# Performance work log

Hardware: AMD Instinct MI355X
Metric: run time of the kernel (lower is better)

## Reference

```python
import math, functools
import jax, jax.numpy as jnp
from jax import lax

D_MODEL = 1024
BATCH = 16
SEQ = 2048
DEPTH = 2
DEC_BATCH = 16
DEC_SEQ = 16
PAST_LEN = 2048

CHUNK = 64
HEAD_DIM = 64
N_MIXERS = 2
A_HEADS = 16
A_LEFT_CHUNKS = 8
A_REL_CLIP = 128
B_Q_HEADS = 16
B_KV_HEADS = 4
B_WINDOW = 128
B_LEFT_CHUNKS = B_WINDOW // CHUNK
D_FF = 2816
ROPE_THETA = 10000.0
LN_EPS = 1e-5
DEEPNORM_ALPHA = (2.0 * DEPTH) ** 0.25
DEEPNORM_BETA = (8.0 * DEPTH) ** -0.25
N_A_LAYERS = (DEPTH + 1) // 2
N_B_LAYERS = DEPTH // 2


def _layer_norm(x, g, b):
    xf = x.astype(jnp.float32)
    mu = jnp.mean(xf, axis=-1, keepdims=True)
    var = jnp.mean(jnp.square(xf - mu), axis=-1, keepdims=True)
    y = (xf - mu) * lax.rsqrt(var + LN_EPS) * g.astype(jnp.float32) + b.astype(jnp.float32)
    return y.astype(x.dtype)


def _post_norm(x, sub, g, b):
    return _layer_norm(DEEPNORM_ALPHA * x + sub, g, b)


def _swiglu(x, w_in, w_down):
    gate, up = jnp.split(x @ w_in, 2, axis=-1)
    return (jax.nn.silu(gate) * up) @ w_down


def _rope(x, pos):
    half = HEAD_DIM // 2
    inv = ROPE_THETA ** (-jnp.arange(half, dtype=jnp.float32) / half)
    ang = pos.astype(jnp.float32)[:, None] * inv[None, :]
    cos = jnp.cos(ang)[None, :, None, :]
    sin = jnp.sin(ang)[None, :, None, :]
    xf = x.astype(jnp.float32)
    x1, x2 = xf[..., :half], xf[..., half:]
    return jnp.concatenate([x1 * cos - x2 * sin, x2 * cos + x1 * sin], axis=-1).astype(x.dtype)


def _split_qkv(h, hq, hkv):
    bsz, t, _ = h.shape
    q, k, v = jnp.split(h, [hq * HEAD_DIM, (hq + hkv) * HEAD_DIM], axis=-1)
    return (q.reshape(bsz, t, hq, HEAD_DIM), k.reshape(bsz, t, hkv, HEAD_DIM),
            v.reshape(bsz, t, hkv, HEAD_DIM))


def _rel_bias(table, q_off, k_off):
    rel = jnp.clip(q_off[:, None] - k_off[None, :], -A_REL_CLIP, A_REL_CLIP) + A_REL_CLIP
    return table.astype(jnp.float32)[:, rel][:, None]


def _attend(q, k, v, valid, bias, sinks):
    s = jnp.einsum("bqhgd,bkhd->bhgqk", q, k, preferred_element_type=jnp.float32) * (HEAD_DIM ** -0.5)
    if bias is not None:
        s = s + bias
    if valid is not None:
        s = jnp.where(valid, s, -jnp.inf)
    if sinks is None:
        p = jax.nn.softmax(s, axis=-1)
    else:
        sk = sinks.astype(jnp.float32)[None, :, :, None, None]
        m = jnp.maximum(jnp.max(s, axis=-1, keepdims=True), sk)
        e = jnp.exp(s - m)
        p = e / (jnp.sum(e, axis=-1, keepdims=True) + jnp.exp(sk - m))
    return jnp.einsum("bhgqk,bkhd->bqhgd", p.astype(v.dtype), v)


def _band_attention(q, k, v, n_left, bias, sinks):
    bsz, s_len, hkv, g, hd = q.shape
    n_chunks = s_len // CHUNK
    pad = n_left * CHUNK
    band = pad + CHUNK
    kp = jnp.pad(k, ((0, 0), (pad, 0), (0, 0), (0, 0)))
    vp = jnp.pad(v, ((0, 0), (pad, 0), (0, 0), (0, 0)))
    qc = jnp.moveaxis(q.reshape(bsz, n_chunks, CHUNK, hkv, g, hd), 1, 0)
    offs = jnp.arange(band) - pad

    def one_chunk(args):
        c, qb = args
        start = c * CHUNK
        kb = lax.dynamic_slice_in_dim(kp, start, band, axis=1)
        vb = lax.dynamic_slice_in_dim(vp, start, band, axis=1)
        valid = (start + offs >= 0)[None, :]
        return _attend(qb, kb, vb, valid, bias, sinks)

    out = lax.map(one_chunk, (jnp.arange(n_chunks), qc))
    return jnp.moveaxis(out, 0, 1).reshape(bsz, s_len, hkv * g * hd)


def _mixer_a_prompt(x, w_qkv, w_o, table):
    bsz, s_len, _ = x.shape
    q, k, v = _split_qkv(x @ w_qkv, A_HEADS, A_HEADS)
    pad = A_LEFT_CHUNKS * CHUNK
    bias = _rel_bias(table, jnp.arange(CHUNK), jnp.arange(pad + CHUNK) - pad)
    o = _band_attention(q.reshape(bsz, s_len, A_HEADS, 1, HEAD_DIM), k, v, A_LEFT_CHUNKS, bias, None)
    keep = min(pad, s_len)
    return o @ w_o, k[:, s_len - keep:], v[:, s_len - keep:]


def _mixer_a_step(x, w_qkv, w_o, table, k_cache, v_cache):
    bsz, t, _ = x.shape
    q, k, v = _split_qkv(x @ w_qkv, A_HEADS, A_HEADS)
    lc = k_cache.shape[1]
    kk = jnp.concatenate([k_cache, k], axis=1)
    vv = jnp.concatenate([v_cache, v], axis=1)
    bias = _rel_bias(table, jnp.arange(t), jnp.arange(lc + t) - lc)
    o = _attend(q.reshape(bsz, t, A_HEADS, 1, HEAD_DIM), kk, vv, None, bias, None)
    return o.reshape(bsz, t, A_HEADS * HEAD_DIM) @ w_o, k, v


def _mixer_b_prompt(x, w_qkv, w_o, sinks):
    bsz, s_len, _ = x.shape
    q, k, v = _split_qkv(x @ w_qkv, B_Q_HEADS, B_KV_HEADS)
    pos = jnp.arange(s_len)
    q, k = _rope(q, pos), _rope(k, pos)
    g = B_Q_HEADS // B_KV_HEADS
    o = _band_attention(q.reshape(bsz, s_len, B_KV_HEADS, g, HEAD_DIM), k, v, B_LEFT_CHUNKS,
                        None, sinks.reshape(B_KV_HEADS, g))
    keep = min(B_WINDOW, s_len)
    return o @ w_o, k[:, s_len - keep:], v[:, s_len - keep:]


def _mixer_b_step(x, w_qkv, w_o, sinks, k_cache, v_cache):
    bsz, t, _ = x.shape
    q, k, v = _split_qkv(x @ w_qkv, B_Q_HEADS, B_KV_HEADS)
    pos = PAST_LEN + jnp.arange(t)
    q, k = _rope(q, pos), _rope(k, pos)
    g = B_Q_HEADS // B_KV_HEADS
    kk = jnp.concatenate([k_cache, k], axis=1)
    vv = jnp.concatenate([v_cache, v], axis=1)
    o = _attend(q.reshape(bsz, t, B_KV_HEADS, g, HEAD_DIM), kk, vv, None, None,
                sinks.reshape(B_KV_HEADS, g))
    return o.reshape(bsz, t, B_Q_HEADS * HEAD_DIM) @ w_o, k, v


def _macaron_layer(x, i, mixer, ln_g, ln_b, w_ffn_in, w_ffn_down):
    x = _post_norm(x, 0.5 * _swiglu(x, w_ffn_in[i, 0], w_ffn_down[i, 0]), ln_g[i, 0], ln_b[i, 0])
    m, k_new, v_new = mixer(x)
    x = _post_norm(x, m, ln_g[i, 1], ln_b[i, 1])
    x = _post_norm(x, 0.5 * _swiglu(x, w_ffn_in[i, 1], w_ffn_down[i, 1]), ln_g[i, 2], ln_b[i, 2])
    return x, k_new, v_new


def setup_inputs(seed: int = 0) -> dict:
    key = jax.random.key(seed)
    ks = jax.random.split(key, 16)
    f32 = jnp.float32

    def nrm(k, shape, scale):
        return scale * jax.random.normal(k, shape, f32)

    la = min(A_LEFT_CHUNKS * CHUNK, PAST_LEN)
    lb = min(B_WINDOW, PAST_LEN)
    qkv_b_cols = (B_Q_HEADS + 2 * B_KV_HEADS) * HEAD_DIM
    return {
        "x_prompt": nrm(ks[0], (BATCH, SEQ, D_MODEL), 1.0),
        "x_sample": nrm(ks[1], (DEC_BATCH, DEC_SEQ, D_MODEL), 1.0),
        "cache_a_k": nrm(ks[2], (N_A_LAYERS, DEC_BATCH, la, A_HEADS, HEAD_DIM), 1.0),
        "cache_a_v": nrm(ks[3], (N_A_LAYERS, DEC_BATCH, la, A_HEADS, HEAD_DIM), 1.0),
        "cache_b_k": nrm(ks[4], (N_B_LAYERS, DEC_BATCH, lb, B_KV_HEADS, HEAD_DIM), 1.0),
        "cache_b_v": nrm(ks[5], (N_B_LAYERS, DEC_BATCH, lb, B_KV_HEADS, HEAD_DIM), 1.0),
        "ln_g": 1.0 + nrm(ks[6], (DEPTH, 3, D_MODEL), 0.02),
        "ln_b": nrm(ks[7], (DEPTH, 3, D_MODEL), 0.02),
        "w_ffn_in": nrm(ks[8], (DEPTH, 2, D_MODEL, 2 * D_FF), D_MODEL ** -0.5),
        "w_ffn_down": nrm(ks[9], (DEPTH, 2, D_FF, D_MODEL), DEEPNORM_BETA * D_FF ** -0.5),
        "w_qkv_a": nrm(ks[10], (N_A_LAYERS, D_MODEL, 3 * A_HEADS * HEAD_DIM), D_MODEL ** -0.5),
        "w_o_a": nrm(ks[11], (N_A_LAYERS, A_HEADS * HEAD_DIM, D_MODEL),
                     DEEPNORM_BETA * (A_HEADS * HEAD_DIM) ** -0.5),
        "rel_bias_a": nrm(ks[12], (N_A_LAYERS, A_HEADS, 2 * A_REL_CLIP + 1), 0.5),
        "w_qkv_b": nrm(ks[13], (N_B_LAYERS, D_MODEL, qkv_b_cols), D_MODEL ** -0.5),
        "w_o_b": nrm(ks[14], (N_B_LAYERS, B_Q_HEADS * HEAD_DIM, D_MODEL),
                     DEEPNORM_BETA * (B_Q_HEADS * HEAD_DIM) ** -0.5),
        "sinks_b": nrm(ks[15], (N_B_LAYERS, B_Q_HEADS), 1.0),
    }


def reference(x_prompt, x_sample, cache_a_k, cache_a_v, cache_b_k, cache_b_v,
              ln_g, ln_b, w_ffn_in, w_ffn_down, w_qkv_a, w_o_a, rel_bias_a,
              w_qkv_b, w_o_b, sinks_b):
    xp, xs = x_prompt, x_sample
    ak_p, av_p, bk_p, bv_p = [], [], [], []
    ak_s, av_s, bk_s, bv_s = [], [], [], []
    for i in range(DEPTH):
        j = i // N_MIXERS
        if i % N_MIXERS == 0:
            mix_p = functools.partial(_mixer_a_prompt, w_qkv=w_qkv_a[j], w_o=w_o_a[j], table=rel_bias_a[j])
            mix_s = functools.partial(_mixer_a_step, w_qkv=w_qkv_a[j], w_o=w_o_a[j], table=rel_bias_a[j],
                                      k_cache=cache_a_k[j], v_cache=cache_a_v[j])
        else:
            mix_p = functools.partial(_mixer_b_prompt, w_qkv=w_qkv_b[j], w_o=w_o_b[j], sinks=sinks_b[j])
            mix_s = functools.partial(_mixer_b_step, w_qkv=w_qkv_b[j], w_o=w_o_b[j], sinks=sinks_b[j],
                                      k_cache=cache_b_k[j], v_cache=cache_b_v[j])
        xp, kp_new, vp_new = _macaron_layer(xp, i, mix_p, ln_g, ln_b, w_ffn_in, w_ffn_down)
        xs, ks_new, vs_new = _macaron_layer(xs, i, mix_s, ln_g, ln_b, w_ffn_in, w_ffn_down)
        if i % N_MIXERS == 0:
            ak_p.append(kp_new); av_p.append(vp_new); ak_s.append(ks_new); av_s.append(vs_new)
        else:
            bk_p.append(kp_new); bv_p.append(vp_new); bk_s.append(ks_new); bv_s.append(vs_new)
    return (xp, xs,
            jnp.stack(ak_p), jnp.stack(av_p), jnp.stack(bk_p), jnp.stack(bv_p),
            jnp.stack(ak_s), jnp.stack(av_s), jnp.stack(bk_s), jnp.stack(bv_s))
```

## Files before the change

### kernel.hip

```cpp
#include <hip/hip_runtime.h>
#include <hip/hip_cooperative_groups.h>
#include <cstdio>
#include <cstdint>
namespace cg = cooperative_groups;
namespace pg8 {
#define PG8_LAS __attribute__((address_space(3)))
typedef unsigned short bf16_t;
typedef short bf16x8 __attribute__((ext_vector_type(8)));
typedef float f32x4 __attribute__((ext_vector_type(4)));
typedef unsigned u32x4 __attribute__((ext_vector_type(4)));
constexpr int BM = 256, BK = 64, HALF = 128, HTB = HALF * BK * 2  , STAGE_BYTES = 8 * HTB, NXCD = 8, WGM = 8;

__host__ __device__ __forceinline__ int lds_byte(int r, int c) { const int st = (r >> 4) * 2 + (c >> 5), rr = r & 15, cc = c & 31, ob = rr * 64 + cc * 2; return st * 1024 + (ob ^ (((ob >> 9) & 1) << 5)); }
__host__ __device__ __forceinline__ void stage_rc(int b, int& R, int& C) { const int st = b / 1024, sb = b % 1024, swz = sb ^ (((sb >> 9) & 1) << 5); R = (st >> 1) * 16 + swz / 64; C = (st & 1) * 32 + (swz % 64) / 2; }
__host__ __device__ __forceinline__ int perm32(int rho) { const int n = rho >> 4, i = rho & 15; return 8 * (i >> 2) + 4 * n + (i & 3); }

struct Unit { int pm, pn; };
struct Gemm { const bf16_t* A; const bf16_t* Bt; int M, N, K; };

struct StaticOrder {
    int nM, nN, nwg, G, c;
    __host__ __device__ void init(int M, int N, int G_, int c_) { nM = M / BM; nN = N / BM; nwg = nM * nN; G = G_; c = c_; }
    __host__ __device__ bool next(int i, Unit& u) const {
        const long L = (long)i * G + c; if (L >= nwg) return false;
// ... 80 lines not shown
            } else {
            PG8_LDB(B0, 0, 0); PG8_SCHED; PG8_LDA(At, 0, 0); PG8_STAGE(PG8_SA(1, 1), a1 + hstep, voffA);
            PG8_WAIT_L(8); PG8_BAR; PG8_WAIT_L(0); PG8_MMA(0, 0, At, B0); PG8_BAR; PG8_SCHED;
            PG8_LDB(B1, 0, 1); PG8_STAGE(PG8_SB(0, 0), b2, voffB);
            PG8_BAR; PG8_WAIT_L(0); PG8_MMA(0, 1, At, B1); PG8_BAR;
            PG8_LDA(At, 0, 1); PG8_STAGE(PG8_SA(0, 0), a2, voffA);
            PG8_BAR; PG8_WAIT_L(0); PG8_MMA(1, 0, At, B0); PG8_BAR; PG8_SCHED;
            PG8_STAGE(PG8_SB(0, 1), b2 + hstep, voffB);
            PG8_WAIT_V(6); PG8_BAR; PG8_MMA(1, 1, At, B1); PG8_BAR;
            PG8_LDB(B0, 1, 0); PG8_SCHED; PG8_LDA(At, 1, 0); PG8_STAGE(PG8_SA(0, 1), a2 + hstep, voffA);
            PG8_WAIT_L(8); PG8_BAR; PG8_WAIT_L(0); PG8_MMA(0, 0, At, B0); PG8_BAR; PG8_SCHED;
            PG8_LDB(B1, 1, 1); PG8_STAGE(PG8_SB(1, 0), b3, voffB);
            PG8_BAR; PG8_WAIT_L(0); PG8_MMA(0, 1, At, B1); PG8_BAR;
            PG8_LDA(At, 1, 1); PG8_STAGE(PG8_SA(1, 0), a3, voffA);
            PG8_BAR; PG8_WAIT_L(0); PG8_MMA(1, 0, At, B0); PG8_BAR; PG8_SCHED;
            PG8_STAGE(PG8_SB(1, 1), b3 + hstep, voffB);
            PG8_WAIT_V(6); PG8_BAR; PG8_MMA(1, 1, At, B1); PG8_BAR;
            }
        }
        if constexpr (ALIGN_EPI) { if (wr == 0) PG8_BAR; }
        if constexpr (!Epi::AFTER_DRAIN) { E(acc, cur, wr, wc, fr, fq); S.done(cur); }
        if (!has_next) break;
#pragma unroll
        for (int a = 0; a < 2; ++a)
#pragma unroll
            for (int b = 0; b < 2; ++b)
#pragma unroll
                for (int m = 0; m < 4; ++m)
#pragma unroll
                    for (int n = 0; n < 2; ++n) acc[a][b][m][n] = (f32x4){0.f, 0.f, 0.f, 0.f};
        cur = nxt; cA = nA; cB = nB; ++ui;
        if constexpr (ALIGN_EPI) { if (wr == 1) PG8_BAR; }
    }
    PG8_WAIT_V(0);
    if constexpr (!ALIGN_EPI) { if (wr == 0) PG8_BAR; }
    PG8_BAR;
    if constexpr (Epi::AFTER_DRAIN) { E.fused(acc, cur, wr, wc, fr, fq, lds, wid, lane); S.done(cur); }
#undef PG8_SA
#undef PG8_SB
#undef PG8_STAGE
#undef PG8_LDA
#undef PG8_LDB
#undef PG8_MMA
#undef PG8_WAIT_V
#undef PG8_WAIT_L
#undef PG8_BAR
#undef PG8_SCHED
}
}
constexpr int DM = 1024, FF = 2816, MP = 32768, MS = 256, MT = MP + MS, SEQ = 2048;
constexpr float ALPHA = 1.4142135623730951f;
constexpr float LOG2E = 1.4426950408889634f;
typedef pg8::bf16_t bf16_t;
typedef pg8::bf16x8 bf16x8;
typedef pg8::f32x4 f32x4;
typedef pg8::u32x4 u32x4;
typedef float f32x2v __attribute__((ext_vector_type(2)));
typedef float f32x16 __attribute__((ext_vector_type(16)));
typedef unsigned u32x2 __attribute__((ext_vector_type(2)));
#define LAS __attribute__((address_space(3)))

constexpr size_t MiB = 1u << 20;
constexpr size_t WS_WIN = 1 * MiB;
constexpr size_t WS_WDN = 45 * MiB;
constexpr size_t WS_WQKVA = 67 * MiB;
constexpr size_t WS_WOA = 73 * MiB;
constexpr size_t WS_WQKVB = 75 * MiB;
constexpr size_t WS_WOB = 78 * MiB;
constexpr size_t WS_MISC = 80 * MiB;
constexpr size_t WS_STA = 82 * MiB;
constexpr size_t WS_STB = 87 * MiB;
constexpr size_t WS_ZB = 92 * MiB;
constexpr size_t WS_KSA = 157 * MiB;
constexpr size_t WS_VTSA = 174 * MiB;
constexpr size_t WS_KSB = 191 * MiB;
constexpr size_t WS_VTSB = 193 * MiB;
constexpr size_t WS_BIG = 195 * MiB;
constexpr size_t BIG_K = (size_t)MT * DM * 2, BIG_VT = BIG_K + (size_t)MP * DM * 2;
constexpr size_t WS_END = 388 * MiB;
constexpr int MC_WIN = 0;
constexpr int MC_QKVA = 4 * 2 * 5632;
constexpr int MC_QKVB = MC_QKVA + 2 * 3072;
constexpr int MC_ROPE = MC_QKVB + 2 * 1536;
constexpr int LDS_BYTES = 131072;
struct Args { const float* in[16]; float* out; unsigned char* ws; int ph_lo, ph_hi; };
typedef const __attribute__((address_space(4))) Args* ArgsP;
__device__ __forceinline__ ArgsP get_args() { ArgsP p = (ArgsP)__builtin_amdgcn_kernarg_segment_ptr(); asm volatile("" : "+s"(p)); return p; }
constexpr size_t OUT_YP = 0, OUT_YS = (size_t)MP * DM, OUT_AKP = OUT_YS + (size_t)MS * DM, OUT_AVP = OUT_AKP + (size_t)16 * 512 * 1024, OUT_BKP = OUT_AVP + (size_t)16 * 512 * 1024,
                 OUT_BVP = OUT_BKP + (size_t)16 * 128 * 256, OUT_AKS = OUT_BVP + (size_t)16 * 128 * 256, OUT_AVS = OUT_AKS + (size_t)16 * 16 * 1024, OUT_BKS = OUT_AVS + (size_t)16 * 16 * 1024,
                 OUT_BVS = OUT_BKS + (size_t)16 * 16 * 256, OUT_END = OUT_BVS + (size_t)16 * 16 * 256;


__device__ __forceinline__ unsigned f2bf(float f) { unsigned u = __builtin_bit_cast(unsigned, f); return (u + 0x7fffu + ((u >> 16) & 1u)) >> 16; }
__device__ __forceinline__ unsigned pk2(float lo, float hi) { return f2bf(lo) | (f2bf(hi) << 16); }
__device__ __forceinline__ float bfround(float f) { return __builtin_bit_cast(float, f2bf(f) << 16); }
__device__ __forceinline__ u32x2 pk4(f32x4 v) { u32x2 r; r.x = pg8::cvt_pk_bf16(v[0], v[1]); r.y = pg8::cvt_pk_bf16(v[2], v[3]); return r; }
__device__ __forceinline__ float wave_sum(float v) {
#pragma unroll
    for (int o = 1; o < 64; o <<= 1) v += __shfl_xor(v, o);
    return v;
}

namespace pg8 {
__device__ __forceinline__ void row_mean_rstd(const float* st, int row, int fq, float& mean, float& rstd) {
    const f32x4* p = (const f32x4*)(st + (unsigned)row * 32 + 8 * fq);
    const f32x4 a = p[0], b = p[1];
    float s = (a[0] + a[2]) + (b[0] + b[2]), q = (a[1] + a[3]) + (b[1] + b[3]);
    s += __shfl_xor(s, 16); s += __shfl_xor(s, 32); q += __shfl_xor(q, 16); q += __shfl_xor(q, 32);
    mean = s * (1.0f / 1024.0f);
    const float var = fmaxf(q * (1.0f / 1024.0f) - mean * mean, 0.f);
    rstd = 1.0f / sqrtf(var + 1e-5f);
}

#define PG8_EPI_WALK() \
    __device__ __forceinline__ void operator()(const f32x4 (&acc)[2][2][4][2], const Unit& u, int wr, int wc, int fr, int fq) const { \
        const Ctx cx = ctx(); \
        _Pragma("unroll") for (int ai = 0; ai < 2; ++ai) _Pragma("unroll") for (int m = 0; m < 4; ++m) { \
            const int row = u.pm * 256 + ai * 128 + wr * 64 + m * 16 + fr; \
            const f32x4 v[2][2] = {{acc[ai][0][m][0], acc[ai][0][m][1]}, {acc[ai][1][m][0], acc[ai][1][m][1]}}; \
            row_op(cx, u.pm, u.pn, wc, row, fq, v); } }

struct EpiSwiglu {
    static constexpr bool PERM = false, AFTER_DRAIN = false;
    int w, cnt;
    struct Ctx { bf16_t* H; const float* st; const float* c1; const float* c2; };
    __device__ __forceinline__ Ctx ctx() const {
        unsigned char* wsp = get_args()->ws; Ctx c;
        c.H = (bf16_t*)(wsp + WS_BIG); c.st = cnt == 0 ? nullptr : (const float*)(wsp + ((cnt & 1) ? WS_STA : WS_STB));
        c.c1 = (const float*)(wsp + WS_MISC) + MC_WIN + w * 2 * 5632; c.c2 = c.c1 + 5632; return c; }
    __device__ __forceinline__ void row_op(const Ctx& cx, int pm, int pn, int wc, int row, int fq, const f32x4 (&v)[2][2]) const {
        const int sb0 = pn * 256 + wc * 32 + 4 * fq, ff0 = pn * 128 + wc * 16 + 4 * fq;
        const bool fold = (cx.st != nullptr);
        float mean = 0.f, rstd = 1.f;
        if (fold) row_mean_rstd(cx.st, row, fq, mean, rstd);
#pragma unroll
        for (int bj = 0; bj < 2; ++bj) {
            f32x4 g = v[bj][0], up = v[bj][1];
            if (fold) {
                const f32x4 c1g = *(const f32x4*)(cx.c1 + sb0 + bj * 128), c1u = *(const f32x4*)(cx.c1 + sb0 + bj * 128 + 16);
                const f32x4 c2g = *(const f32x4*)(cx.c2 + sb0 + bj * 128), c2u = *(const f32x4*)(cx.c2 + sb0 + bj * 128 + 16);
                g = (g - mean * c1g) * rstd + c2g; up = (up - mean * c1u) * rstd + c2u;
            }
            f32x4 hv;
#pragma unroll
            for (int j = 0; j < 4; ++j) hv[j] = g[j] * __builtin_amdgcn_rcpf(1.0f + __expf(-g[j])) * up[j];
            *(u32x2*)(cx.H + (unsigned)row * FF + ff0 + bj * 64) = pk4(hv);
        }
    }
    PG8_EPI_WALK()
};

struct EpiResid {
    static constexpr bool PERM = false, AFTER_DRAIN = false;
    int cnt; float cs;
    struct Ctx { float* Z; const float* xp; const float* xs; const float* stp; const float* g; const float* b; float* stn; bf16_t* Zb; };
    __device__ __forceinline__ Ctx ctx() const {
        unsigned char* wsp = get_args()->ws; Ctx c;
        c.Z = get_args()->out; c.xp = get_args()->in[0]; c.xs = get_args()->in[1];
        c.stp = cnt == 0 ? nullptr : (const float*)(wsp + ((cnt & 1) ? WS_STA : WS_STB)); c.stn = (float*)(wsp + ((cnt & 1) ? WS_STB : WS_STA));
        const int lni = cnt > 0 ? cnt - 1 : 0;
        c.g = get_args()->in[6] + lni * DM; c.b = get_args()->in[7] + lni * DM; c.Zb = (bf16_t*)(wsp + WS_ZB); return c; }
    __device__ __forceinline__ void row_op(const Ctx& cx, int pm, int pn, int wc, int row, int fq, const f32x4 (&v)[2][2]) const {
        const int col0 = pn * 256 + wc * 32 + 4 * fq;
        const bool first = (cx.stp == nullptr);
        float mean = 0.f, rstd = 1.f;
        if (!first) row_mean_rstd(cx.stp, row, fq, mean, rstd);
        const float* src = first ? (pm < 128 ? cx.xp + (unsigned)row * DM : cx.xs + (unsigned)(row - MP) * DM) : cx.Z + (unsigned)row * DM;
// ... 204 lines not shown
        const int qp = qpos0 + r;
        const bool farblk = MODE_A && (qpos0 - (k0 + 31) >= 128);
        float mx = -1e30f;
#pragma unroll
        for (int i = 0; i < 16; ++i) {
            const int key = k0 + 16 * (i >> 3) + 8 * h + (i & 7);
            float bias = 0.f;
            if (MODE_A) {
                if (farblk) bias = tconst;
                else { int rel = qp - key; rel = rel < -128 ? -128 : (rel > 128 ? 128 : rel); bias = tab[rel + 128] * LOG2E; }
            }
            float v = S[i] * SC + bias;
            if (key >= nvalid) v = -1e30f;
            t[i] = v; mx = fmaxf(mx, v);
        }
        mx = fmaxf(mx, __shfl_xor(mx, 32));
        const float mnew = fmaxf(mrun, mx);
        const float alpha = __builtin_amdgcn_exp2f(mrun - mnew);
        mrun = mnew;
        float ps = 0.f;
#pragma unroll
        for (int i = 0; i < 16; ++i) { t[i] = __builtin_amdgcn_exp2f(t[i] - mnew); ps += t[i]; }
        l = l * alpha + ps;
#pragma unroll
        for (int i = 0; i < 16; ++i) { O0[i] *= alpha; O1[i] *= alpha; }
        bf16x8 pf[2];
#pragma unroll
        for (int s = 0; s < 2; ++s) {
            u32x4 w; w.x = pg8::cvt_pk_bf16(t[8 * s + 0], t[8 * s + 1]); w.y = pg8::cvt_pk_bf16(t[8 * s + 2], t[8 * s + 3]);
            w.z = pg8::cvt_pk_bf16(t[8 * s + 4], t[8 * s + 5]); w.w = pg8::cvt_pk_bf16(t[8 * s + 6], t[8 * s + 7]);
            pf[s] = __builtin_bit_cast(bf16x8, w);
        }
        O0 = __builtin_amdgcn_mfma_f32_32x32x16_bf16(vf[0][0], pf[0], O0, 0, 0, 0);
        O0 = __builtin_amdgcn_mfma_f32_32x32x16_bf16(vf[0][1], pf[1], O0, 0, 0, 0);
        O1 = __builtin_amdgcn_mfma_f32_32x32x16_bf16(vf[1][0], pf[0], O1, 0, 0, 0);
        O1 = __builtin_amdgcn_mfma_f32_32x32x16_bf16(vf[1][1], pf[1], O1, 0, 0, 0);
    }
    l += __shfl_xor(l, 32);
    const float inv = 1.0f / l;
    if (r < nq) {
        bf16_t* op = Orow0 + (size_t)r * ldo + 4 * h;
#pragma unroll
        for (int g = 0; g < 4; ++g) {
            f32x4 a = (f32x4){O0[4 * g], O0[4 * g + 1], O0[4 * g + 2], O0[4 * g + 3]} * inv;
            f32x4 b = (f32x4){O1[4 * g], O1[4 * g + 1], O1[4 * g + 2], O1[4 * g + 3]} * inv;
            *(u32x2*)(op + 8 * g) = pk4(a);
            *(u32x2*)(op + 32 + 8 * g) = pk4(b);
        }
    }
}

__device__ __forceinline__ void prep_weight_item(const float* W, int K, int N, int cb0, int cb1, const float* g, const float* b, bf16_t* Bt, int row0, float* c1, float* c2,
                                                 LAS float* scr, int lane) {
    const int c = lane & 31, col = c < 16 ? cb0 + c : cb1 + c - 16;
    float a1 = 0.f, a2 = 0.f;
    for (int k0 = 0; k0 < K; k0 += 64) {
#pragma unroll 8
        for (int i = 0; i < 32; ++i) {
            const int kk = 2 * i + (lane >> 5);
            const float w = W[(size_t)(k0 + kk) * N + col];
            float v = w;
            if (g) { v = w * g[k0 + kk]; a2 += w * b[k0 + kk]; }
            v = bfround(v); a1 += v;
            scr[kk * 33 + c] = v;
        }
        asm volatile("s_waitcnt lgkmcnt(0)" ::: "memory");
        const int c8 = lane & 7;
#pragma unroll
        for (int j = 0; j < 4; ++j) {
            const int n = (lane >> 3) + 8 * j; const LAS float* s = scr + (8 * c8) * 33 + n;
            u32x4 o;
            o.x = (__builtin_bit_cast(unsigned, s[0 * 33]) >> 16) | (__builtin_bit_cast(unsigned, s[1 * 33]) & 0xffff0000u);
            o.y = (__builtin_bit_cast(unsigned, s[2 * 33]) >> 16) | (__builtin_bit_cast(unsigned, s[3 * 33]) & 0xffff0000u);
            o.z = (__builtin_bit_cast(unsigned, s[4 * 33]) >> 16) | (__builtin_bit_cast(unsigned, s[5 * 33]) & 0xffff0000u);
            o.w = (__builtin_bit_cast(unsigned, s[6 * 33]) >> 16) | (__builtin_bit_cast(unsigned, s[7 * 33]) & 0xffff0000u);
            *(u32x4*)(Bt + (size_t)(row0 + n) * K + k0 + 8 * c8) = o;
        }
        asm volatile("s_waitcnt lgkmcnt(0)" ::: "memory");
    }
    a1 += __shfl_xor(a1, 32); a2 += __shfl_xor(a2, 32);
    if (c1 && lane < 32) { c1[row0 + c] = a1; c2[row0 + c] = a2; }
}
constexpr int N_PHASES = 16;
__device__ const double ROPE_INV[32] = {1.0, 0.7498942093324559, 0.5623413251903491, 0.4216965034285822, 0.31622776601683794, 0.23713737056616552, 0.1778279410038923, 0.1333521432163324, 0.1,
    0.07498942093324558, 0.05623413251903491, 0.042169650342858224, 0.03162277660168379, 0.023713737056616554, 0.01778279410038923, 0.01333521432163324, 0.01, 0.007498942093324558,
    0.005623413251903491, 0.004216965034285823, 0.0031622776601683794, 0.0023713737056616554, 0.0017782794100389228, 0.001333521432163324, 0.001, 0.0007498942093324559, 0.0005623413251903491,
    0.00042169650342858224, 0.00031622776601683794, 0.00023713737056616554, 0.00017782794100389227, 0.0001333521432163324};


#define AIN(i) ((const float*)get_args()->in[i])
#define x_p AIN(0)
#define x_s AIN(1)
#define cak AIN(2)
#define cav AIN(3)
#define cbk AIN(4)
#define cbv AIN(5)
#define ln_g AIN(6)
#define ln_b AIN(7)
#define w_in AIN(8)
#define w_dn AIN(9)
#define w_qkva AIN(10)
#define w_oa AIN(11)
#define relb AIN(12)
#define w_qkvb AIN(13)
#define w_ob AIN(14)
#define sinks AIN(15)
#define out ((float*)get_args()->out)
#define WSP ((unsigned char*)get_args()->ws)
#define Win ((bf16_t*)(WSP + WS_WIN))
#define Wdn ((bf16_t*)(WSP + WS_WDN))
#define Wqkva ((bf16_t*)(WSP + WS_WQKVA))
#define Woa ((bf16_t*)(WSP + WS_WOA))
#define Wqkvb ((bf16_t*)(WSP + WS_WQKVB))
#define Wob ((bf16_t*)(WSP + WS_WOB))
#define misc ((float*)(WSP + WS_MISC))
#define stA ((float*)(WSP + WS_STA))
#define stB ((float*)(WSP + WS_STB))
#define Zb ((bf16_t*)(WSP + WS_ZB))
#define Ksa ((bf16_t*)(WSP + WS_KSA))
#define Vtsa ((bf16_t*)(WSP + WS_VTSA))
#define Ksb ((bf16_t*)(WSP + WS_KSB))
#define Vtsb ((bf16_t*)(WSP + WS_VTSB))
#define Hb ((bf16_t*)(WSP + WS_BIG))
#define Qb ((bf16_t*)(WSP + WS_BIG))
#define Kpb ((bf16_t*)(WSP + WS_BIG + BIG_K))
#define Vtpb ((bf16_t*)(WSP + WS_BIG + BIG_VT))
#define rope (misc + MC_ROPE)
__global__ void __launch_bounds__(512, 2) fwd_kernel(Args args) {
    extern __shared__ __attribute__((aligned(16))) unsigned char lds_raw[];
    LAS unsigned char* lds = (LAS unsigned char*)lds_raw;
    cg::grid_group grid = cg::this_grid();
    const int tid = threadIdx.x, lane = tid & 63, wave = __builtin_amdgcn_readfirstlane(tid >> 6);
    const int G = gridDim.x, bid = blockIdx.x;
    const int lo = args.ph_lo, hi = args.ph_hi;
#define IN(k) (lo <= (k) && (k) < hi)
#define SEAM(k) do { if (IN(k) && IN((k) + 1)) grid.sync(); } while (0)

    if (IN(0)) {
        const int gw = bid * 8 + wave, NGW = G * 8;
        const long gt = (long)bid * 512 + tid, NGT = (long)G * 512;
        LAS float* scr = (LAS float*)(lds + wave * 16384);
        for (int it = gw; it < 1040; it += NGW) {
            int r = it;
            if (r < 704) { const int w = r / 176, grp = r % 176;
                const int lnidx = (w == 1) ? 1 : (w == 2) ? 2 : 4;
                const float* g = (w == 0) ? nullptr : ln_g + lnidx * DM; const float* b = (w == 0) ? nullptr : ln_b + lnidx * DM;
                prep_weight_item(w_in + (size_t)w * DM * 2 * FF, DM, 2 * FF, grp * 16, FF + grp * 16, g, b, Win + (size_t)w * 2 * FF * DM, grp * 32,
                                 misc + MC_WIN + w * 2 * 5632, misc + MC_WIN + w * 2 * 5632 + 5632, scr, lane);
                continue; }
            r -= 704;
            if (r < 128) { const int w = r / 32, grp = r % 32;
                prep_weight_item(w_dn + (size_t)w * FF * DM, FF, DM, grp * 32, grp * 32 + 16, nullptr, nullptr, Wdn + (size_t)w * DM * FF, grp * 32, nullptr, nullptr, scr, lane);
                continue; }
            r -= 128;
            if (r < 96) { prep_weight_item(w_qkva, DM, 3072, r * 32, r * 32 + 16, ln_g + 0 * DM, ln_b + 0 * DM, Wqkva, r * 32, misc + MC_QKVA, misc + MC_QKVA + 3072, scr, lane); continue; }
            r -= 96;
            if (r < 32) { prep_weight_item(w_oa, DM, DM, r * 32, r * 32 + 16, nullptr, nullptr, Woa, r * 32, nullptr, nullptr, scr, lane); continue; }
            r -= 32;
            if (r < 48) { int cb0, cb1; if (r < 40) { cb0 = (r >> 1) * 64 + 16 * (r & 1); cb1 = cb0 + 32; } else { cb0 = r * 32; cb1 = cb0 + 16; }
                prep_weight_item(w_qkvb, DM, 1536, cb0, cb1, ln_g + 3 * DM, ln_b + 3 * DM, Wqkvb, r * 32, misc + MC_QKVB, misc + MC_QKVB + 1536, scr, lane); continue; }
            r -= 48;
            prep_weight_item(w_ob, DM, DM, r * 32, r * 32 + 16, nullptr, nullptr, Wob, r * 32, nullptr, nullptr, scr, lane);
        }
        for (long i = gt; i < (long)MT * 128; i += NGT) {
            const int row = (int)(i >> 7), c8 = (int)(i & 127);
            const float* src = (row < MP ? x_p + (size_t)row * DM : x_s + (size_t)(row - MP) * DM) + c8 * 8;
            const f32x4 a = *(const f32x4*)src, b = *(const f32x4*)(src + 4);
            u32x4 o; o.x = pk2(a[0], a[1]); o.y = pk2(a[2], a[3]); o.z = pk2(b[0], b[1]); o.w = pk2(b[2], b[3]);
            *(u32x4*)(Zb + (size_t)row * DM + c8 * 8) = o;
        }
        for (long i = gt; i < 2064 * 32; i += NGT) {
            const int pos = (int)(i >> 5), fi = (int)(i & 31);
            const double a = (double)pos * ROPE_INV[fi];
            const double n = __builtin_floor(a * 0.15915494309189535);
            const float rr = (float)__builtin_fma(-n, 6.283185307179586, a);
            rope[2 * i] = cosf(rr); rope[2 * i + 1] = sinf(rr);
        }
        for (long i = gt; i < 16L * 544 * 128; i += NGT) {
            const int c8 = (int)(i & 127); const int bp = (int)(i >> 7); const int b = bp / 544, pos = bp % 544;
            u32x4 o = (u32x4){0u, 0u, 0u, 0u};
            if (pos < 512) { const float* src = cak + ((size_t)(b * 512 + pos) * DM + c8 * 8); const f32x4 a = *(const f32x4*)src, c = *(const f32x4*)(src + 4);
                o.x = pk2(a[0], a[1]); o.y = pk2(a[2], a[3]); o.z = pk2(c[0], c[1]); o.w = pk2(c[2], c[3]); }
            if (pos < 512 || pos >= 528) *(u32x4*)(Ksa + (size_t)bp * DM + c8 * 8) = o;
        }
        for (long i = gt; i < 16L * 16 * 68 * 64; i += NGT) {
            const int d = (int)(i & 63); long t = i >> 6; const int p8 = (int)(t % 68); t /= 68; const int h = (int)(t & 15), b = (int)(t >> 4);
            u32x4 o = (u32x4){0u, 0u, 0u, 0u};
            if (p8 < 64) { float v[8];
#pragma unroll
                for (int e = 0; e < 8; ++e) v[e] = cav[((size_t)(b * 512 + p8 * 8 + e) * 16 + h) * 64 + d];
                o.x = pk2(v[0], v[1]); o.y = pk2(v[2], v[3]); o.z = pk2(v[4], v[5]); o.w = pk2(v[6], v[7]); }
            if (p8 < 64 || p8 >= 66) *(u32x4*)(Vtsa + ((size_t)((b * 16 + h) * 64 + d) * 544 + p8 * 8)) = o;
        }
        for (long i = gt; i < 16L * 160 * 32; i += NGT) {
            const int c8 = (int)(i & 31); const int bp = (int)(i >> 5); const int b = bp / 160, pos = bp % 160;
            u32x4 o = (u32x4){0u, 0u, 0u, 0u};
            if (pos < 128) { const float* src = cbk + ((size_t)(b * 128 + pos) * 256 + c8 * 8); const f32x4 a = *(const f32x4*)src, c = *(const f32x4*)(src + 4);
                o.x = pk2(a[0], a[1]); o.y = pk2(a[2], a[3]); o.z = pk2(c[0], c[1]); o.w = pk2(c[2], c[3]); }
            if (pos < 128 || pos >= 144) *(u32x4*)(Ksb + (size_t)bp * 256 + c8 * 8) = o;
        }
        for (long i = gt; i < 16L * 4 * 20 * 64; i += NGT) {
            const int d = (int)(i & 63); long t = i >> 6; const int p8 = (int)(t % 20); t /= 20; const int h = (int)(t & 3), b = (int)(t >> 2);
            u32x4 o = (u32x4){0u, 0u, 0u, 0u};
            if (p8 < 16) { float v[8];
#pragma unroll
                for (int e = 0; e < 8; ++e) v[e] = cbv[((size_t)(b * 128 + p8 * 8 + e) * 4 + h) * 64 + d];
                o.x = pk2(v[0], v[1]); o.y = pk2(v[2], v[3]); o.z = pk2(v[4], v[5]); o.w = pk2(v[6], v[7]); }
            if (p8 < 16 || p8 >= 18) *(u32x4*)(Vtsb + ((size_t)((b * 4 + h) * 64 + d) * 160 + p8 * 8)) = o;
        }
    }
    SEAM(0);

#pragma unroll 1
    for (int s = 0; s < 14; ++s) {
        if (IN(s + 1)) {
            const int L = s / 7, k = s % 7;
            const int c = 3 * L + (k > 1) + (k > 4);
            if (false) {}
#ifndef NO_SW
            else if (k == 0 || k == 5) {
                const int w = 2 * L + (k == 5);
                pg8::Gemm g{Zb, Win + (size_t)w * 2 * FF * DM, MP, 2 * FF, DM}; pg8::StaticOrder S; S.init(MP, 2 * FF, G, bid);
                pg8::EpiSwiglu E{w, c};
                pg8::small_gemm<pg8::EpiSwiglu>(lds, g.A, g.Bt, g.N, g.K, E);
                pg8::gemm_phase<pg8::EpiSwiglu, pg8::StaticOrder, true, true>(lds, g, S, E);
            }
#endif
#ifndef NO_RES
            else if (k == 1 || k == 6 || k == 4) {
                const bool wo = (k == 4);
                const bf16_t* Bt = wo ? (L == 0 ? Woa : Wob) : Wdn + (size_t)(2 * L + (k == 6)) * DM * FF;
                pg8::Gemm g{wo ? Qb : Hb, Bt, MP, DM, wo ? DM : FF}; pg8::StaticOrder S; S.init(MP, DM, G, bid);
                pg8::EpiResid E{c, wo ? 1.0f : 0.5f};
                pg8::small_gemm<pg8::EpiResid>(lds, g.A, g.Bt, g.N, g.K, E);
                pg8::gemm_phase<pg8::EpiResid, pg8::StaticOrder, true, true>(lds, g, S, E);
            }
#endif
#ifndef NO_QKV
            else if (k == 2) {
                if (L == 0) {
                    pg8::Gemm g{Zb, Wqkva, MP, 3072, DM}; pg8::StaticOrder S; S.init(MP, 3072, G, bid);
                    pg8::EpiQkvA E{c};
                    pg8::small_gemm<pg8::EpiQkvA>(lds, g.A, g.Bt, g.N, g.K, E);
                    pg8::gemm_phase<pg8::EpiQkvA, pg8::StaticOrder, true, true>(lds, g, S, E);
                } else {
                    pg8::Gemm g{Zb, Wqkvb, MP, 1536, DM}; pg8::StaticOrder S; S.init(MP, 1536, G, bid);
                    pg8::EpiQkvB E{c};
                    pg8::small_gemm<pg8::EpiQkvB>(lds, g.A, g.Bt, g.N, g.K, E);
                    pg8::gemm_phase<pg8::EpiQkvB, pg8::StaticOrder, true, true>(lds, g, S, E);
                }
            }
#endif
#ifndef NO_ATT
            else {
                int lane_o = threadIdx.x & 63; asm volatile("" : "+v"(lane_o)); const int lane = lane_o;
                for (int bu = bid; bu < 2048 + 32; bu += G) {
                    if (L == 0) {
                        if (bu < 2048) { const int b = bu >> 7, h = (bu >> 3) & 15, chunk = (bu & 7) * 4 + (wave >> 1), half = wave & 1;
                            const size_t row0 = (size_t)b * 2048 + chunk * 64 + half * 32;
                            attn_wave<true>(Qb + row0 * DM + h * 64, DM, 32, Kpb + (size_t)b * 2048 * DM + h * 64, DM, Vtpb + (size_t)((b * 16 + h) * 64) * 2048, 2048,
                                            (chunk > 8 ? chunk - 8 : 0) * 2, (chunk + 1) * 2, 1 << 30, chunk * 64 + half * 32, relb + h * 257, 0.f, Qb + row0 * DM + h * 64, DM, lane);
                        } else { const int wu = (bu - 2048) * 8 + wave, b = wu >> 4, h = wu & 15; const size_t row0 = (size_t)MP + b * 16;
                            attn_wave<true>(Qb + row0 * DM + h * 64, DM, 16, Ksa + (size_t)b * 544 * DM + h * 64, DM, Vtsa + (size_t)((b * 16 + h) * 64) * 544, 544,
                                            0, 17, 528, 512, relb + h * 257, 0.f, Qb + row0 * DM + h * 64, DM, lane);
                        }
                    } else {
                        if (bu < 2048) { const int b = bu >> 7, kvh = (bu >> 5) & 3, chunk = bu & 31, qh = kvh * 4 + (wave >> 1), half = wave & 1;
                            const size_t row0 = (size_t)b * 2048 + chunk * 64 + half * 32;
                            attn_wave<false>(Qb + row0 * DM + qh * 64, DM, 32, Kpb + (size_t)b * 2048 * 256 + kvh * 64, 256, Vtpb + (size_t)((b * 4 + kvh) * 64) * 2048, 2048,
                                             (chunk > 2 ? chunk - 2 : 0) * 2, (chunk + 1) * 2, 1 << 30, 0, nullptr, sinks[qh], Qb + row0 * DM + qh * 64, DM, lane);
                        } else { const int wu = (bu - 2048) * 8 + wave, b = wu >> 4, qh = wu & 15, kvh = qh >> 2; const size_t row0 = (size_t)MP + b * 16;
                            attn_wave<false>(Qb + row0 * DM + qh * 64, DM, 16, Ksb + (size_t)b * 160 * 256 + kvh * 64, 256, Vtsb + (size_t)((b * 4 + kvh) * 64) * 160, 160,
                                             0, 5, 144, 0, nullptr, sinks[qh], Qb + row0 * DM + qh * 64, DM, lane);
                        }
                    }
                }
            }
#endif
        }
        SEAM(s + 1);
    }
    if (IN(15)) {
        const int gw = bid * 8 + wave, NGW = G * 8;
        const float* g = ln_g + 5 * DM; const float* b = ln_b + 5 * DM;
        f32x4 gv[4], bv[4];
#pragma unroll
        for (int j = 0; j < 4; ++j) { gv[j] = *(const f32x4*)(g + 4 * lane + 256 * j); bv[j] = *(const f32x4*)(b + 4 * lane + 256 * j); }
        for (int row = gw; row < MT; row += NGW) {
            float* zr = out + (size_t)row * DM + 4 * lane;
            f32x4 v[4]; float s = 0.f;
#pragma unroll
            for (int j = 0; j < 4; ++j) { v[j] = *(const f32x4*)(zr + 256 * j); s += (v[j][0] + v[j][1]) + (v[j][2] + v[j][3]); }
            const float mean = wave_sum(s) * (1.0f / DM); float s2 = 0.f;
#pragma unroll
            for (int j = 0; j < 4; ++j) { v[j] = v[j] - mean; s2 += (v[j][0] * v[j][0] + v[j][1] * v[j][1]) + (v[j][2] * v[j][2] + v[j][3] * v[j][3]); }
            const float rstd = 1.0f / sqrtf(wave_sum(s2) * (1.0f / DM) + 1e-5f);
#pragma unroll
            for (int j = 0; j < 4; ++j) *(f32x4*)(zr + 256 * j) = v[j] * rstd * gv[j] + bv[j];
        }
    }
#undef IN
#undef SEAM
}

#undef AIN
#undef x_p
#undef x_s
#undef cak
#undef cav
#undef cbk
#undef cbv
#undef ln_g
#undef ln_b
#undef w_in
#undef w_dn
#undef w_qkva
#undef w_oa
#undef relb
#undef w_qkvb
#undef w_ob
#undef sinks
#undef out
#undef WSP
#undef Win
#undef Wdn
#undef Wqkva
#undef Woa
#undef Wqkvb
#undef Wob
#undef misc
#undef stA
#undef stB
#undef Zb
#undef Ksa
#undef Vtsa
#undef Ksb
#undef Vtsb
#undef Hb
#undef Qb
#undef Kpb
#undef Vtpb
#undef rope
#ifndef N_LAUNCH_MODE
#define N_LAUNCH_MODE 1
#endif
extern "C" void kernel_launch(void* const* d_in, const int* in_sizes, int n_in, void* d_out, int out_size, void* d_ws, size_t ws_size, hipStream_t stream) {
    static int grid = 0;
    if (grid == 0) {
        if (n_in != 16 || ws_size < WS_END || (size_t)out_size != OUT_END) { fprintf(stderr, "kernel_launch: unexpected problem (n_in %d, out %d, ws %zu)\n", n_in, out_size, ws_size); grid = -1; return; }
        int dev = 0, cus = 0, per_cu = 0;
        (void)hipGetDevice(&dev); (void)hipDeviceGetAttribute(&cus, hipDeviceAttributeMultiprocessorCount, dev);
        if (hipFuncSetAttribute((const void*)fwd_kernel, hipFuncAttributeMaxDynamicSharedMemorySize, LDS_BYTES) != hipSuccess) { fprintf(stderr, "kernel_launch: hipFuncSetAttribute failed\n"); grid = -1; return; }
        if (hipOccupancyMaxActiveBlocksPerMultiprocessor(&per_cu, (const void*)fwd_kernel, 512, LDS_BYTES) != hipSuccess || per_cu < 1) { fprintf(stderr, "kernel_launch: occupancy query gave %d\n", per_cu); per_cu = 1; }
        (void)hipGetLastError();
        grid = cus * per_cu;
        fprintf(stderr, "kernel_launch: grid %d (cus %d x %d)\n", grid, cus, per_cu);
    }
    if (grid < 0) return;
    Args a{};
    for (int i = 0; i < 16; ++i) a.in[i] = (const float*)d_in[i];
    a.out = (float*)d_out; a.ws = (unsigned char*)d_ws;
    if (N_LAUNCH_MODE == 1) {
        a.ph_lo = 0; a.ph_hi = N_PHASES;
        void* kargs[] = {&a};
        hipError_t e = hipLaunchCooperativeKernel((const void*)fwd_kernel, dim3(grid), dim3(512), kargs, LDS_BYTES, stream);
        if (e != hipSuccess) fprintf(stderr, "cooperative launch failed: %s (grid %d)\n", hipGetErrorString(e), grid);
    } else {
        for (int p = 0; p < N_PHASES; ++p) { a.ph_lo = p; a.ph_hi = p + 1; hipLaunchKernelGGL(fwd_kernel, dim3(grid), dim3(512), LDS_BYTES, stream, a); }
    }
}
```

Before: 4.657 ms.

## Replace cooperative grid.sync seams with hierarchical per-XCD atomic barrier

Adds a two-level barrier: workgroups first meet on a counter for their own XCD (chip die), then one leader per XCD meets on a global counter. Every phase seam except the first now uses this barrier instead of cg grid.sync, which is meant to cut cross-die atomic traffic and barrier latency. It also adds PROBE_DUP macros that can repeat phases or barriers for timing experiments, a 16 KiB workspace memset per launch, and a spin-timeout escape. The cost is an extra memset launch, and correctness depends on the custom barrier counters and fences.

```diff
diff --git a/kernel.hip b/kernel.hip
--- a/kernel.hip
+++ b/kernel.hip
@@ -186,7 +186,7 @@
 constexpr int MC_QKVA = 4 * 2 * 5632;
 constexpr int MC_QKVB = MC_QKVA + 2 * 3072;
 constexpr int MC_ROPE = MC_QKVB + 2 * 1536;
-constexpr int LDS_BYTES = 131072;
+constexpr int LDS_BYTES = 131072 + 64;
 struct Args { const float* in[16]; float* out; unsigned char* ws; int ph_lo, ph_hi; };
 typedef const __attribute__((address_space(4))) Args* ArgsP;
 __device__ __forceinline__ ArgsP get_args() { ArgsP p = (ArgsP)__builtin_amdgcn_kernarg_segment_ptr(); asm volatile("" : "+s"(p)); return p; }
@@ -557,6 +557,83 @@
     if (c1 && lane < 32) { c1[row0 + c] = a1; c2[row0 + c] = a2; }
 }
 constexpr int N_PHASES = 16;
+#include <cstdint>
+#include <cstdlib>
+#include <vector>
+
+#include <cstdint>
+#include <cstdlib>
+#include <vector>
+
+#define XB_TMO      128
+#define XB_XCNT(j)  (256  + 64 * (j))
+#define XB_XSUB(j)  (1280 + 64 * (j))
+#define XB_XGEN(j)  (2304 + 64 * (j))
+#define XB_TOP      3328
+#define XB_TOPGEN   3392
+#define XCD_BAR_WORDS 3456
+#define XB_SPIN_CAP (1u << 18)
+
+__device__ __forceinline__ unsigned xb_ld(unsigned* p)              { return __hip_atomic_load(p, __ATOMIC_RELAXED, __HIP_MEMORY_SCOPE_AGENT); }
+__device__ __forceinline__ unsigned xb_add(unsigned* p, unsigned v) { return __hip_atomic_fetch_add(p, v, __ATOMIC_RELAXED, __HIP_MEMORY_SCOPE_AGENT); }
+__device__ __forceinline__ unsigned xb_xcc_id() { return (unsigned)__builtin_amdgcn_s_getreg((3 << 11) | 20) & 0xFu; }
+#define XB_SPIN(cond, bar) do { unsigned _sp = 0; while (cond) { __builtin_amdgcn_s_sleep(1); \
+    if ((++_sp & 255u) == 0u) { if (xb_ld(&(bar)[XB_TMO])) break; if (_sp > XB_SPIN_CAP) { atomicAdd(&(bar)[XB_TMO], 1u); break; } } } } while (0)
+
+struct XcdBarrier {
+    unsigned* bar; unsigned x;
+    volatile LAS unsigned* st;
+};
+
+__device__ __forceinline__ XcdBarrier xcd_barrier_post(unsigned* bar, volatile LAS unsigned* st) {
+    XcdBarrier b; b.bar = bar; b.x = xb_xcc_id(); b.st = st;
+    if (threadIdx.x == 0) (void)xb_add(&bar[XB_XCNT(b.x)], 1u);
+    return b;
+}
+__device__ __forceinline__ void xcd_barrier_complete(unsigned* bar, unsigned x, unsigned& nloc, unsigned& nx) {
+    const unsigned G = gridDim.x * gridDim.y * gridDim.z;
+    unsigned sum, cnt, mine, sp = 0u;
+    for (;;) {
+        sum = 0u; cnt = 0u; mine = 0u;
+#pragma unroll
+        for (unsigned j = 0; j < 16; ++j) { const unsigned c = xb_ld(&bar[XB_XCNT(j)]); sum += c; cnt += (c > 0u) ? 1u : 0u; mine = (j == x) ? c : mine; }
+        if (sum == G) break;
+        __builtin_amdgcn_s_sleep(1);
+        if ((++sp & 255u) == 0u) { if (xb_ld(&bar[XB_TMO])) break; if (sp > XB_SPIN_CAP) { atomicAdd(&bar[XB_TMO], 1u); break; } }
+    }
+    nloc = mine > 0u ? mine : 1u; nx = cnt > 0u ? cnt : 1u;
+}
+
+__device__ __forceinline__ void xcd_barrier(const XcdBarrier& b) {
+    asm volatile("s_waitcnt vmcnt(0)" ::: "memory");
+    __syncthreads();
+    if (threadIdx.x == 0) {
+        unsigned* bar = b.bar;
+        __builtin_amdgcn_s_waitcnt(0);
+        unsigned nloc = b.st[0], nx = b.st[1];
+        if (nloc == 0u) { xcd_barrier_complete(bar, b.x, nloc, nx); b.st[0] = nloc; b.st[1] = nx; }
+        const unsigned old = xb_add(&bar[XB_XSUB(b.x)], 1u);
+        const unsigned gen = old / nloc;
+        if (old + 1u == (gen + 1u) * nloc) {
+            __builtin_amdgcn_fence(__ATOMIC_RELEASE, "agent");
+            asm volatile("s_waitcnt vmcnt(0)" ::: "memory");
+            const unsigned og = xb_add(&bar[XB_TOP], 1u);
+            const unsigned tg = og / nx;
+            if (og + 1u == (tg + 1u) * nx) xb_add(&bar[XB_TOPGEN], 1u);
+            else XB_SPIN(xb_ld(&bar[XB_TOPGEN]) == tg, bar);
+            __builtin_amdgcn_fence(__ATOMIC_ACQUIRE, "agent");
+            xb_add(&bar[XB_XGEN(b.x)], 1u);
+            asm volatile("s_waitcnt vmcnt(0)" ::: "memory");
+        } else {
+            XB_SPIN(xb_ld(&bar[XB_XGEN(b.x)]) == gen, bar);
+            __builtin_amdgcn_fence(__ATOMIC_ACQUIRE, "agent");
+            asm volatile("s_waitcnt vmcnt(0)" ::: "memory");
+        }
+    }
+    __syncthreads();
+}
+
+
 __device__ const double ROPE_INV[32] = {1.0, 0.7498942093324559, 0.5623413251903491, 0.4216965034285822, 0.31622776601683794, 0.23713737056616552, 0.1778279410038923, 0.1333521432163324, 0.1,
     0.07498942093324558, 0.05623413251903491, 0.042169650342858224, 0.03162277660168379, 0.023713737056616554, 0.01778279410038923, 0.01333521432163324, 0.01, 0.007498942093324558,
     0.005623413251903491, 0.004216965034285823, 0.0031622776601683794, 0.0023713737056616554, 0.0017782794100389228, 0.001333521432163324, 0.001, 0.0007498942093324559, 0.0005623413251903491,
@@ -607,11 +684,19 @@
     cg::grid_group grid = cg::this_grid();
     const int tid = threadIdx.x, lane = tid & 63, wave = __builtin_amdgcn_readfirstlane(tid >> 6);
     const int G = gridDim.x, bid = blockIdx.x;
+    if (tid < 4) ((LAS unsigned*)(lds + 131072))[tid] = 0u;
+    __syncthreads();
+    const XcdBarrier xbar = xcd_barrier_post((unsigned*)WSP, (volatile LAS unsigned*)(lds + 131072));
     const int lo = args.ph_lo, hi = args.ph_hi;
 #define IN(k) (lo <= (k) && (k) < hi)
-#define SEAM(k) do { if (IN(k) && IN((k) + 1)) grid.sync(); } while (0)
-
-    if (IN(0)) {
+#ifndef PROBE_DUP
+#define PROBE_DUP 0
+#endif
+#define SEAM(k) do { if (IN(k) && IN((k) + 1)) { if ((k) == 0) grid.sync(); else { xcd_barrier(xbar); if (PROBE_DUP & 1) xcd_barrier(xbar); } } } while (0)
+
+    if (IN(0))
+#pragma unroll 1
+    for (int rep = 0; rep < ((PROBE_DUP & 8) ? 2 : 1); ++rep) {
         const int gw = bid * 8 + wave, NGW = G * 8;
         const long gt = (long)bid * 512 + tid, NGT = (long)G * 512;
         LAS float* scr = (LAS float*)(lds + wave * 16384);
@@ -693,7 +778,9 @@
             const int c = 3 * L + (k > 1) + (k > 4);
             if (false) {}
 #ifndef NO_SW
-            else if (k == 0 || k == 5) {
+            else if (k == 0 || k == 5)
+#pragma unroll 1
+            for (int rep = 0; rep < ((PROBE_DUP & 2) ? 2 : 1); ++rep) {
                 const int w = 2 * L + (k == 5);
                 pg8::Gemm g{Zb, Win + (size_t)w * 2 * FF * DM, MP, 2 * FF, DM}; pg8::StaticOrder S; S.init(MP, 2 * FF, G, bid);
                 pg8::EpiSwiglu E{w, c};
@@ -712,7 +799,9 @@
             }
 #endif
 #ifndef NO_QKV
-            else if (k == 2) {
+            else if (k == 2)
+#pragma unroll 1
+            for (int rep = 0; rep < ((PROBE_DUP & 8) ? 2 : 1); ++rep) {
                 if (L == 0) {
                     pg8::Gemm g{Zb, Wqkva, MP, 3072, DM}; pg8::StaticOrder S; S.init(MP, 3072, G, bid);
                     pg8::EpiQkvA E{c};
@@ -727,26 +816,29 @@
             }
 #endif
 #ifndef NO_ATT
-            else {
+            else
+#pragma unroll 1
+            for (int rep = 0; rep < ((PROBE_DUP & 4) ? 2 : 1); ++rep) {
+                bf16_t* Ob = ((PROBE_DUP & 4) && rep == 0) ? (bf16_t*)(WSP + 400 * MiB) : Qb;
                 int lane_o = threadIdx.x & 63; asm volatile("" : "+v"(lane_o)); const int lane = lane_o;
                 for (int bu = bid; bu < 2048 + 32; bu += G) {
                     if (L == 0) {
                         if (bu < 2048) { const int b = bu >> 7, h = (bu >> 3) & 15, chunk = (bu & 7) * 4 + (wave >> 1), half = wave & 1;
                             const size_t row0 = (size_t)b * 2048 + chunk * 64 + half * 32;
                             attn_wave<true>(Qb + row0 * DM + h * 64, DM, 32, Kpb + (size_t)b * 2048 * DM + h * 64, DM, Vtpb + (size_t)((b * 16 + h) * 64) * 2048, 2048,
-                                            (chunk > 8 ? chunk - 8 : 0) * 2, (chunk + 1) * 2, 1 << 30, chunk * 64 + half * 32, relb + h * 257, 0.f, Qb + row0 * DM + h * 64, DM, lane);
+                                            (chunk > 8 ? chunk - 8 : 0) * 2, (chunk + 1) * 2, 1 << 30, chunk * 64 + half * 32, relb + h * 257, 0.f, Ob + row0 * DM + h * 64, DM, lane);
                         } else { const int wu = (bu - 2048) * 8 + wave, b = wu >> 4, h = wu & 15; const size_t row0 = (size_t)MP + b * 16;
                             attn_wave<true>(Qb + row0 * DM + h * 64, DM, 16, Ksa + (size_t)b * 544 * DM + h * 64, DM, Vtsa + (size_t)((b * 16 + h) * 64) * 544, 544,
-                                            0, 17, 528, 512, relb + h * 257, 0.f, Qb + row0 * DM + h * 64, DM, lane);
+                                            0, 17, 528, 512, relb + h * 257, 0.f, Ob + row0 * DM + h * 64, DM, lane);
                         }
                     } else {
                         if (bu < 2048) { const int b = bu >> 7, kvh = (bu >> 5) & 3, chunk = bu & 31, qh = kvh * 4 + (wave >> 1), half = wave & 1;
                             const size_t row0 = (size_t)b * 2048 + chunk * 64 + half * 32;
                             attn_wave<false>(Qb + row0 * DM + qh * 64, DM, 32, Kpb + (size_t)b * 2048 * 256 + kvh * 64, 256, Vtpb + (size_t)((b * 4 + kvh) * 64) * 2048, 2048,
-                                             (chunk > 2 ? chunk - 2 : 0) * 2, (chunk + 1) * 2, 1 << 30, 0, nullptr, sinks[qh], Qb + row0 * DM + qh * 64, DM, lane);
+                                             (chunk > 2 ? chunk - 2 : 0) * 2, (chunk + 1) * 2, 1 << 30, 0, nullptr, sinks[qh], Ob + row0 * DM + qh * 64, DM, lane);
                         } else { const int wu = (bu - 2048) * 8 + wave, b = wu >> 4, qh = wu & 15, kvh = qh >> 2; const size_t row0 = (size_t)MP + b * 16;
                             attn_wave<false>(Qb + row0 * DM + qh * 64, DM, 16, Ksb + (size_t)b * 160 * 256 + kvh * 64, 256, Vtsb + (size_t)((b * 4 + kvh) * 64) * 160, 160,
-                                             0, 5, 144, 0, nullptr, sinks[qh], Qb + row0 * DM + qh * 64, DM, lane);
+                                             0, 5, 144, 0, nullptr, sinks[qh], Ob + row0 * DM + qh * 64, DM, lane);
                         }
                     }
                 }
@@ -832,6 +924,7 @@
         fprintf(stderr, "kernel_launch: grid %d (cus %d x %d)\n", grid, cus, per_cu);
     }
     if (grid < 0) return;
+    if (hipMemsetAsync(d_ws, 0, 16384, stream) != hipSuccess) { fprintf(stderr, "kernel_launch: memset failed\n"); return; }
     Args a{};
     for (int i = 0; i < 16; ++i) a.in[i] = (const float*)d_in[i];
     a.out = (float*)d_out; a.ws = (unsigned char*)d_ws;
```

After: 4.410 ms. 5.3% less time.
